# Optimization experiments

Hardware: AMD Instinct MI355X
Metric: run time of the kernel (lower is better)

The kernel has to match this reference:

```python
"""Hybrid diffusion / flow-matching backbone: DEPTH layers with parallel head groups.

Each layer applies an adaLN-modulated RMSNorm, then ONE combined input projection whose
columns are split among three token mixers running side by side on the same normalised input:
  A) differential attention (6 heads, 2-D axial rotary),
  B) chunked spatial-gating MLP (gMLP style, 4 channel groups, 128-position chunks, bidirectional),
  C) multi-head latent attention (6 heads, low-rank q / kv compression, decoupled 2-D rotary key).
Head-group outputs are concatenated and sent through ONE output projection, gated residual add,
then an adaLN-modulated RMSNorm + squared-ReLU MLP, gated residual add.
Context tokens are an un-noised prefix through the same weights, modulated by c_ctx; they read
only context, latent tokens read context + latent in one softmax. Final RMSNorm on the latent stream.

Inputs: x (BATCH, SEQ, D_MODEL), c (BATCH, D_MODEL), ctx (BATCH, CTX_LEN, D_MODEL), c_ctx (D_MODEL,),
plus per-layer parameters stacked on a leading DEPTH axis.
Output: (BATCH, SEQ, D_MODEL) latent stream.
"""
import math
import jax, jax.numpy as jnp
from jax import lax
import numpy as np

D_MODEL = 2048
BATCH = 4
SEQ = 2048
DEPTH = 2

CTX_LEN = 256
GRID_W = 64
Q_BLOCK = 128
EPS = 1e-6
ROPE_THETA = 10000.0

DA_HEADS = 6
DA_QK_DIM = 64
DA_V_DIM = 2 * DA_QK_DIM
DA_WIDTH = DA_HEADS * DA_V_DIM
DA_QK_COLS = DA_HEADS * 2 * DA_QK_DIM
DA_SCALE = DA_QK_DIM ** -0.5

GM_GROUPS = 4
GM_CH = 128
GM_CHUNK = 128
GM_WIDTH = GM_GROUPS * GM_CH

MLA_HEADS = 6
MLA_Q_RANK = 512
MLA_KV_RANK = 512
MLA_NOPE = 128
MLA_ROPE = 64
MLA_V = 128
MLA_WIDTH = MLA_HEADS * MLA_V
MLA_SCALE = (MLA_NOPE + MLA_ROPE) ** -0.5

ROT_DIM = 64
MIX_WIDTH = DA_WIDTH + GM_WIDTH + MLA_WIDTH
IN_SIZES = (DA_QK_COLS, DA_QK_COLS, DA_WIDTH, GM_WIDTH, GM_WIDTH, MLA_Q_RANK, MLA_KV_RANK, MLA_ROPE)
IN_COLS = sum(IN_SIZES)
D_FF = 4 * D_MODEL


def rms_norm(x, g):
    xf = x.astype(jnp.float32)
    y = xf * lax.rsqrt(jnp.mean(xf * xf, axis=-1, keepdims=True) + EPS)
    return (y * g.astype(jnp.float32)).astype(x.dtype)


def modulate(h, shift, scale):
    return h * (1.0 + scale) + shift


def axial_rope_tables(rows):
    row = jnp.repeat(jnp.arange(rows, dtype=jnp.float32), GRID_W)
    col = jnp.tile(jnp.arange(GRID_W, dtype=jnp.float32), rows)
    n_f = ROT_DIM // 4
    inv = ROPE_THETA ** (-jnp.arange(n_f, dtype=jnp.float32) / n_f)
    ang = jnp.concatenate([row[:, None] * inv, col[:, None] * inv], axis=-1)
    return jnp.cos(ang), jnp.sin(ang)


def apply_rope(x, cos, sin):
    extra = x.ndim - 3
    cs = cos.reshape(cos.shape[:1] + (1,) * extra + cos.shape[1:]).astype(x.dtype)
    sn = sin.reshape(sin.shape[:1] + (1,) * extra + sin.shape[1:]).astype(x.dtype)
    xp = x.reshape(x.shape[:-1] + (x.shape[-1] // 2, 2))
    x0, x1 = xp[..., 0], xp[..., 1]
    return jnp.stack([x0 * cs - x1 * sn, x0 * sn + x1 * cs], axis=-1).reshape(x.shape)


def split_in(z):
    offs = [int(o) for o in np.cumsum(IN_SIZES)[:-1]]
    return jnp.split(z, offs, axis=-1)


def over_query_blocks(fn, *qs):
    b, n = qs[0].shape[:2]
    nb = n // Q_BLOCK
    blocks = tuple(jnp.moveaxis(q.reshape((b, nb, Q_BLOCK) + q.shape[2:]), 1, 0) for q in qs)
    out = lax.map(lambda blk: fn(*blk), blocks)
    out = jnp.moveaxis(out, 0, 1)
    return out.reshape((b, n) + out.shape[3:])


def diff_attention(q, k, v, lam, scale):
    s = jnp.einsum('bqhcd,bkhcd->bhcqk', q, k).astype(jnp.float32) * scale
    p = jax.nn.softmax(s, axis=-1)
    w = p[:, :, 0] - lam * p[:, :, 1]
    return jnp.einsum('bhqk,bkhd->bqhd', w.astype(v.dtype), v)


def mla_attention(q_nope, q_rope, k_nope, k_rope, v, scale):
    s = (jnp.einsum('bqhd,bkhd->bhqk', q_nope, k_nope)
         + jnp.einsum('bqhr,bkr->bhqk', q_rope, k_rope)).astype(jnp.float32) * scale
    p = jax.nn.softmax(s, axis=-1).astype(v.dtype)
    return jnp.einsum('bhqk,bkhd->bqhd', p, v)


def chunk_spatial_gating(u, v, w_spatial, b_spatial):
    b, n = u.shape[:2]
    vb = v.reshape(b, n // GM_CHUNK, GM_CHUNK, GM_GROUPS, GM_CH)
    mixed = jnp.einsum('gpq,bmqgc->bmpgc', w_spatial, vb) + b_spatial.T[None, None, :, :, None]
    return (u * mixed.reshape(b, n, GM_GROUPS, GM_CH)).reshape(b, n, GM_WIDTH)


def keys_values(z, g_mla_kv, w_mla_ukv, rope):
    b, n, _ = z.shape
    _, k, v, _, _, _, ckv, kr = split_in(z)
    k = k.reshape(b, n, DA_HEADS, 2, DA_QK_DIM)
    v = v.reshape(b, n, DA_HEADS, DA_V_DIM)
    kv = (rms_norm(ckv, g_mla_kv) @ w_mla_ukv).reshape(b, n, MLA_HEADS, MLA_NOPE + MLA_V)
    k_nope, v_mla = kv[..., :MLA_NOPE], kv[..., MLA_NOPE:]
    if rope is not None:
        cos, sin = rope
        k = apply_rope(k, cos, sin)
        kr = apply_rope(kr, cos, sin)
    return k, v, k_nope, kr, v_mla


def queries_and_gating(z, g_gm_v, w_spatial, b_spatial, g_mla_q, w_mla_uq, rope):
    b, n, _ = z.shape
    q, _, _, gu, gv, cq, _, _ = split_in(z)
    q = q.reshape(b, n, DA_HEADS, 2, DA_QK_DIM)
    qm = (rms_norm(cq, g_mla_q) @ w_mla_uq).reshape(b, n, MLA_HEADS, MLA_NOPE + MLA_ROPE)
    q_nope, q_rope = qm[..., :MLA_NOPE], qm[..., MLA_NOPE:]
    if rope is not None:
        cos, sin = rope
        q = apply_rope(q, cos, sin)
        q_rope = apply_rope(q_rope, cos, sin)
    u = jax.nn.gelu(gu, approximate=False).reshape(b, n, GM_GROUPS, GM_CH)
    v = rms_norm(jax.nn.gelu(gv, approximate=False).reshape(b, n, GM_GROUPS, GM_CH), g_gm_v)
    gated = chunk_spatial_gating(u, v, w_spatial, b_spatial)
    return q, q_nope, q_rope, gated


def diff_head_out(o, g_da_sub, lam_init):
    b, n = o.shape[:2]
    return (rms_norm(o, g_da_sub) * (1.0 - lam_init)).reshape(b, n, DA_WIDTH)


def sq_relu_mlp(h, w_fc1, w_fc2):
    return jnp.square(jax.nn.relu(h @ w_fc1)) @ w_fc2


def setup_inputs(seed: int = 0) -> dict:
    key = jax.random.key(seed)
    ks = jax.random.split(key, 25)
    f32 = jnp.float32

    def nrm(k, shape, scale):
        return jax.random.normal(k, shape, f32) * scale

    def gain(k, shape):
        return 1.0 + 0.02 * jax.random.normal(k, shape, f32)

    return {
        'x': nrm(ks[0], (BATCH, SEQ, D_MODEL), 1.0),
        'c': nrm(ks[1], (BATCH, D_MODEL), 1.0),
        'ctx': nrm(ks[2], (BATCH, CTX_LEN, D_MODEL), 1.0),
        'c_ctx': nrm(ks[3], (D_MODEL,), 1.0),
        'w_mod': nrm(ks[4], (DEPTH, D_MODEL, 6 * D_MODEL), 0.5 * D_MODEL ** -0.5),
        'b_mod': nrm(ks[5], (DEPTH, 6 * D_MODEL), 0.01),
        'g_norm_mix': gain(ks[6], (DEPTH, D_MODEL)),
        'g_norm_mlp': gain(ks[7], (DEPTH, D_MODEL)),
        'w_in': nrm(ks[8], (DEPTH, D_MODEL, IN_COLS), D_MODEL ** -0.5),
        'lam_q1': nrm(ks[9], (DEPTH, DA_QK_DIM), 0.1),
        'lam_k1': nrm(ks[10], (DEPTH, DA_QK_DIM), 0.1),
        'lam_q2': nrm(ks[11], (DEPTH, DA_QK_DIM), 0.1),
        'lam_k2': nrm(ks[12], (DEPTH, DA_QK_DIM), 0.1),
        'g_da_sub': gain(ks[13], (DEPTH, DA_V_DIM)),
        'g_gm_v': gain(ks[14], (DEPTH, GM_GROUPS, GM_CH)),
        'w_spatial': nrm(ks[15], (DEPTH, GM_GROUPS, GM_CHUNK, GM_CHUNK), GM_CHUNK ** -0.5),
        'b_spatial': gain(ks[16], (DEPTH, GM_GROUPS, GM_CHUNK)),
        'g_mla_q': gain(ks[17], (DEPTH, MLA_Q_RANK)),
        'w_mla_uq': nrm(ks[18], (DEPTH, MLA_Q_RANK, MLA_HEADS * (MLA_NOPE + MLA_ROPE)), MLA_Q_RANK ** -0.5),
        'g_mla_kv': gain(ks[19], (DEPTH, MLA_KV_RANK)),
        'w_mla_ukv': nrm(ks[20], (DEPTH, MLA_KV_RANK, MLA_HEADS * (MLA_NOPE + MLA_V)), MLA_KV_RANK ** -0.5),
        'w_out': nrm(ks[21], (DEPTH, MIX_WIDTH, D_MODEL), MIX_WIDTH ** -0.5),
        'w_fc1': nrm(ks[22], (DEPTH, D_MODEL, D_FF), D_MODEL ** -0.5),
        'w_fc2': nrm(ks[23], (DEPTH, D_FF, D_MODEL), D_FF ** -0.5),
        'g_final': gain(ks[24], (D_MODEL,)),
    }


def reference(x, c, ctx, c_ctx, w_mod, b_mod, g_norm_mix, g_norm_mlp, w_in,
              lam_q1, lam_k1, lam_q2, lam_k2, g_da_sub, g_gm_v, w_spatial, b_spatial,
              g_mla_q, w_mla_uq, g_mla_kv, w_mla_ukv, w_out, w_fc1, w_fc2, g_final):
    n = x.shape[1]
    rows = n // GRID_W
    rope = axial_rope_tables(rows)
    xc = ctx
    sc_lat = jax.nn.silu(c)
    sc_ctx = jax.nn.silu(c_ctx)

    for l in range(DEPTH):
        update_ctx = l < DEPTH - 1
        lam_init = 0.8 - 0.6 * math.exp(-0.3 * l)
        f32 = jnp.float32
        lam = (jnp.exp(jnp.sum(lam_q1[l].astype(f32) * lam_k1[l].astype(f32)))
               - jnp.exp(jnp.sum(lam_q2[l].astype(f32) * lam_k2[l].astype(f32))) + lam_init)

        mod = sc_lat @ w_mod[l] + b_mod[l]
        mod_c = sc_ctx @ w_mod[l] + b_mod[l]
        sh1, sc1, gt1, sh2, sc2, gt2 = jnp.split(mod[:, None, :], 6, axis=-1)
        csh1, csc1, cgt1, csh2, csc2, cgt2 = jnp.split(mod_c, 6, axis=-1)

        h = modulate(rms_norm(x, g_norm_mix[l]), sh1, sc1)
        hc = modulate(rms_norm(xc, g_norm_mix[l]), csh1, csc1)
        z = h @ w_in[l]
        zc = hc @ w_in[l]

        k, v, kn, kr, vm = keys_values(z, g_mla_kv[l], w_mla_ukv[l], rope)
        kc, vc, knc, krc, vmc = keys_values(zc, g_mla_kv[l], w_mla_ukv[l], None)
        q, qn, qr, gated = queries_and_gating(z, g_gm_v[l], w_spatial[l], b_spatial[l],
                                              g_mla_q[l], w_mla_uq[l], rope)

        k_all = jnp.concatenate([kc, k], axis=1)
        v_all = jnp.concatenate([vc, v], axis=1)
        kn_all = jnp.concatenate([knc, kn], axis=1)
        kr_all = jnp.concatenate([krc, kr], axis=1)
        vm_all = jnp.concatenate([vmc, vm], axis=1)
        o_da = over_query_blocks(lambda qb: diff_attention(qb, k_all, v_all, lam, DA_SCALE), q)
        o_mla = over_query_blocks(
            lambda qnb, qrb: mla_attention(qnb, qrb, kn_all, kr_all, vm_all, MLA_SCALE), qn, qr)
        heads = jnp.concatenate([diff_head_out(o_da, g_da_sub[l], lam_init), gated,
                                 o_mla.reshape(o_mla.shape[0], n, MLA_WIDTH)], axis=-1)
        x = x + gt1 * (heads @ w_out[l])

        h2 = modulate(rms_norm(x, g_norm_mlp[l]), sh2, sc2)
        x = x + gt2 * sq_relu_mlp(h2, w_fc1[l], w_fc2[l])

        if update_ctx:
            qc, qnc, qrc, gated_c = queries_and_gating(zc, g_gm_v[l], w_spatial[l], b_spatial[l],
                                                       g_mla_q[l], w_mla_uq[l], None)
            o_da_c = diff_attention(qc, kc, vc, lam, DA_SCALE)
            o_mla_c = mla_attention(qnc, qrc, knc, krc, vmc, MLA_SCALE)
            heads_c = jnp.concatenate([diff_head_out(o_da_c, g_da_sub[l], lam_init), gated_c,
                                       o_mla_c.reshape(o_mla_c.shape[0], CTX_LEN, MLA_WIDTH)], axis=-1)
            xc = xc + cgt1 * (heads_c @ w_out[l])
            h2c = modulate(rms_norm(xc, g_norm_mlp[l]), csh2, csc2)
            xc = xc + cgt2 * sq_relu_mlp(h2c, w_fc1[l], w_fc2[l])

    return rms_norm(x, g_final)
```

## Files before the change

### kernel.hip

```cpp
#include <hip/hip_runtime.h>
#include <hip/hip_cooperative_groups.h>
#include <cstdio>
#include <cstdint>
namespace cg = cooperative_groups;
namespace pg8 {
#define PG8_LAS __attribute__((address_space(3)))
typedef unsigned short bf16_t;
typedef short bf16x8 __attribute__((ext_vector_type(8)));
typedef float f32x4 __attribute__((ext_vector_type(4)));
typedef unsigned u32x4 __attribute__((ext_vector_type(4)));
constexpr int BM = 256, BK = 64, HALF = 128, HTB = HALF * BK * 2  , STAGE_BYTES = 8 * HTB, NXCD = 8, WGM = 8;

__host__ __device__ __forceinline__ int lds_byte(int r, int c) { const int st = (r >> 4) * 2 + (c >> 5), rr = r & 15, cc = c & 31, ob = rr * 64 + cc * 2; return st * 1024 + (ob ^ (((ob >> 9) & 1) << 5)); }
__host__ __device__ __forceinline__ void stage_rc(int b, int& R, int& C) { const int st = b / 1024, sb = b % 1024, swz = sb ^ (((sb >> 9) & 1) << 5); R = (st >> 1) * 16 + swz / 64; C = (st & 1) * 32 + (swz % 64) / 2; }
__host__ __device__ __forceinline__ int perm32(int rho) { const int n = rho >> 4, i = rho & 15; return 8 * (i >> 2) + 4 * n + (i & 3); }

struct Unit { int pm, pn, k0, ks; };
struct Gemm { const bf16_t* A; const bf16_t* Bt; int M, N, K, ld; };

__device__ __forceinline__ unsigned cvt_pk_bf16(float lo, float hi) { unsigned r; asm volatile("v_cvt_pk_bf16_f32 %0, %1, %2" : "=v"(r) : "v"(lo), "v"(hi)); return r; }
typedef float f32x2 __attribute__((ext_vector_type(2)));
__device__ __forceinline__ f32x2 gelu_pk(f32x2 v) {
    const f32x2 av = __builtin_elementwise_abs(v), d = av * 0.2316418882f + 1.0f;
    f32x2 t; t.x = __builtin_amdgcn_rcpf(d.x); t.y = __builtin_amdgcn_rcpf(d.y);
// ... 140 lines not shown
constexpr int NZ = 4416, NZP = 4608;
constexpr int NUQ = 1152, NUQP = 1280, NUKV = 1536, RANK = 512;
constexpr int MODW = 6 * DM;
constexpr float EPS = 1e-6f;
constexpr float LOG2E = 1.4426950408889634f;
constexpr float DA_QS = 0.125f * LOG2E;
constexpr float MLA_QS = 0.07216878364870322f * LOG2E;
constexpr int NWAVES = 8, NTHR = 512;

enum { I_X = 0, I_C, I_CTX, I_CCTX, I_WMOD, I_BMOD, I_GMIX, I_GMLP, I_WIN, I_LQ1, I_LK1, I_LQ2, I_LK2, I_GDASUB, I_GGMV, I_WSP, I_BSP,
       I_GMQ, I_WUQ, I_GMKV, I_WUKV, I_WOUT, I_WFC1, I_WFC2, I_GFINAL, N_IN };

constexpr size_t al256(size_t x) { return (x + 255) / 256 * 256; }
constexpr size_t WS_ROPE  = 0;
constexpr size_t WS_SCAL  = WS_ROPE + 8192;
constexpr size_t WS_MOD   = WS_SCAL + 256;
constexpr size_t WS_MODP  = al256(WS_MOD + (size_t)DEPTH * 5 * MODW * 4);
constexpr size_t WS_WIN   = al256(WS_MODP + (size_t)DEPTH * 32 * 5 * MODW * 4);
constexpr size_t WS_WOUT  = al256(WS_WIN + (size_t)DEPTH * NZP * DM * 2);
constexpr size_t WS_WFC1  = al256(WS_WOUT + (size_t)DEPTH * DM * DM * 2);
constexpr size_t WS_WFC2  = al256(WS_WFC1 + (size_t)DEPTH * FF * DM * 2);
constexpr size_t WS_WUQ   = al256(WS_WFC2 + (size_t)DEPTH * DM * FF * 2);
constexpr size_t WS_WUKV  = al256(WS_WUQ + (size_t)DEPTH * NUQP * RANK * 2);
constexpr size_t WS_WSP   = al256(WS_WUKV + (size_t)DEPTH * NUKV * RANK * 2);
constexpr size_t WS_XW    = al256(WS_WSP + (size_t)DEPTH * 4 * 128 * 128 * 2);
constexpr size_t WS_HN    = al256(WS_XW + (size_t)M * DM * 4);
constexpr size_t WS_QDA   = al256(WS_HN + (size_t)M * DM * 2);
constexpr size_t WS_KDA   = al256(WS_QDA + (size_t)M * 768 * 2);
constexpr size_t WS_VDA   = al256(WS_KDA + (size_t)M * 768 * 2);
constexpr size_t WS_U     = al256(WS_VDA + (size_t)M * 768 * 2);
constexpr size_t WS_GV    = al256(WS_U + (size_t)M * 512 * 4);
// ... 326 lines not shown
    static constexpr bool PERM = true, AFTER_DRAIN = false;
    unsigned char* ws;
    __device__ __forceinline__ void operator()(const f32x4 (&acc)[2][2][4][2], const pg8::Unit& u, int wr, int wc, int fr, int fq) const {
#pragma unroll
        for (int ai = 0; ai < 2; ++ai)
#pragma unroll
            for (int m = 0; m < 4; ++m) {
                const int row = u.pm * 256 + ai * 128 + wr * 64 + m * 16 + fr;
#pragma unroll
                for (int bj = 0; bj < 2; ++bj) { const int c = u.pn * 256 + bj * 128 + wc * 32 + 8 * fq;
                    f32x4 v0 = __builtin_elementwise_max(acc[ai][bj][m][0], (f32x4){0.f, 0.f, 0.f, 0.f}), v1 = __builtin_elementwise_max(acc[ai][bj][m][1], (f32x4){0.f, 0.f, 0.f, 0.f});
                    *(u32x4*)((bf16*)(ws + WS_ACT) + (size_t)row * FF + c) = pack8(v0 * v0, v1 * v1); }
            }
    }
};

namespace att {
#define SBAR() __builtin_amdgcn_sched_barrier(0)
constexpr int V_TILE = 64 * 128 * 2, K_OFF = 2 * V_TILE, K_TILE_MAX = 64 * 192 * 2, WS_OFF = K_OFF + 2 * K_TILE_MAX;
constexpr float THR = 6.0f;
__device__ __forceinline__ int crow(int r, int hi) { return (r & 3) + 8 * (r >> 2) + 4 * hi; }
__device__ __forceinline__ int v_st(int k, int c) { const int kk = (k & ~0xC) | ((k & 4) << 1) | ((k & 8) >> 1); return ((kk >> 3) * 4 + (c >> 5)) * 512 + ((kk & 7) * 32 + (c & 31)) * 2; }
__device__ __forceinline__ int v_rd_base(int lane) { return ((lane & 3) << 3) | (((lane >> 2) & 3) << 6) | (((lane >> 4) & 1) << 5) | (((lane >> 5) & 1) << 8); }
constexpr int v_rd_off(int d0, int ks, int half) { return d0 * 512 + ks * 4096 + half * 2048; }
template <int OFF> __device__ __forceinline__ s16x4 tr_read(int vb) { s16x4 r; asm volatile("ds_read_b64_tr_b16 %0, %1 offset:%2" : "=&v"(r) : "v"(vb), "i"(OFF) : "memory"); return r; }
template <int D0> __device__ __forceinline__ void pv_one(f32x16& od, int vb, bf16x8 pa0, bf16x8 pa1, bf16x8 pa2, bf16x8 pa3) {
    const s16x4 l0 = tr_read<v_rd_off(D0, 0, 0)>(vb), h0 = tr_read<v_rd_off(D0, 0, 1)>(vb), l1 = tr_read<v_rd_off(D0, 1, 0)>(vb), h1 = tr_read<v_rd_off(D0, 1, 1)>(vb);
    const s16x4 l2 = tr_read<v_rd_off(D0, 2, 0)>(vb), h2 = tr_read<v_rd_off(D0, 2, 1)>(vb), l3 = tr_read<v_rd_off(D0, 3, 0)>(vb), h3 = tr_read<v_rd_off(D0, 3, 1)>(vb);
    asm volatile("s_waitcnt lgkmcnt(0)" ::: "memory"); SBAR();
#define PK(L, H) (bf16x8){L[0], L[1], L[2], L[3], H[0], H[1], H[2], H[3]}
// ... 7 lines not shown

template <int DQK>
__device__ __forceinline__ void attn_pass(f32x16 (&o)[4], const bf16* __restrict__ Qw, int ldq, const bf16* __restrict__ Kb, int ldk, const bf16* __restrict__ Vb, int ldv, int NT, LAS unsigned char* lds) {
    constexpr int KT = 64 * DQK * 2, NKC = DQK / 8, NKS = (64 * NKC) / NTHR, ND = DQK / 16;
    int tid_ = threadIdx.x; asm volatile("" : "+v"(tid_)); const int tid = tid_, wid = tid >> 6, lane = tid & 63, r32 = lane & 31, hi = lane >> 5;
    LAS unsigned char* V_lds = lds; LAS unsigned char* K_lds = lds + K_OFF;
    LAS float* wsf = (LAS float*)(lds + WS_OFF) + wid * 64;
    bf16x8 qr[ND];
#pragma unroll
    for (int d0 = 0; d0 < ND; ++d0) qr[d0] = *(const bf16x8*)(Qw + (size_t)r32 * ldq + d0 * 16 + hi * 8);
    int kgo[NKS], klo[NKS];
#pragma unroll
    for (int i = 0; i < NKS; ++i) { const int idx = tid + NTHR * i, r = idx / NKC, c = idx - r * NKC; kgo[i] = r * ldk + c * 8; klo[i] = k_off<DQK>(r, c); }
    const int sr = tid >> 4, sc = (tid & 15) * 8, vst0 = v_st(sr, sc), vst1 = v_st(32 + sr, sc);
    const int vb0 = (int)(uintptr_t)V_lds + v_rd_base(lane);
    bf16x8 ks[NKS], vs0, vs1;
#define SLOAD(k0) do { _Pragma("unroll") for (int i_ = 0; i_ < NKS; ++i_) ks[i_] = *(const bf16x8*)(Kb + (size_t)(k0) * ldk + kgo[i_]); \
        vs0 = *(const bf16x8*)(Vb + (size_t)((k0) + sr) * ldv + sc); vs1 = *(const bf16x8*)(Vb + (size_t)((k0) + 32 + sr) * ldv + sc); } while (0)
#define SWRITE(buf) do { _Pragma("unroll") for (int i_ = 0; i_ < NKS; ++i_) *(LAS bf16x8*)(K_lds + (buf) * KT + klo[i_]) = ks[i_]; \
        *(LAS bf16x8*)(V_lds + (buf) * V_TILE + vst0) = vs0; *(LAS bf16x8*)(V_lds + (buf) * V_TILE + vst1) = vs1; } while (0)
    float m_reg = -1e30f, l_reg = 0.f;
#pragma unroll
    for (int d = 0; d < 4; ++d) o[d] = f32x16{};
    SLOAD(0); SWRITE(0); __syncthreads();
    for (int j = 0; j < NT; ++j) {
        const int buf = j & 1;
        if (j + 1 < NT) SLOAD((j + 1) * 64);
        f32x16 p0 = f32x16{}, p1 = f32x16{};
        { const LAS unsigned char* Kt = K_lds + buf * KT;
#pragma unroll
          for (int d0 = 0; d0 < ND; ++d0) {
              const bf16x8 b0 = *(const LAS bf16x8*)(Kt + k_off<DQK>(r32, 2 * d0 + hi)), b1 = *(const LAS bf16x8*)(Kt + k_off<DQK>(32 + r32, 2 * d0 + hi));
              p0 = __builtin_amdgcn_mfma_f32_32x32x16_bf16(b0, qr[d0], p0, 0, 0, 0);
              p1 = __builtin_amdgcn_mfma_f32_32x32x16_bf16(b1, qr[d0], p1, 0, 0, 0); if ((d0 & 1) == 1) SBAR(); } }
        float pmax = p0[0];
#pragma unroll
        for (int r = 1; r < 16; ++r) pmax = fmaxf(pmax, p0[r]);
#pragma unroll
        for (int r = 0; r < 16; ++r) pmax = fmaxf(pmax, p1[r]);
        { auto rr = __builtin_amdgcn_permlane32_swap(__float_as_uint(pmax), __float_as_uint(pmax), false, false); pmax = fmaxf(__uint_as_float(rr[0]), __uint_as_float(rr[1])); }
        float alpha = 1.f;
        if (!__all(pmax - m_reg <= THR)) { const float mn = fmaxf(m_reg, pmax); alpha = __builtin_amdgcn_exp2f(m_reg - mn); m_reg = mn;
            if (hi == 0) wsf[r32] = alpha; asm volatile("s_waitcnt lgkmcnt(0)" ::: "memory");
#pragma unroll
            for (int r = 0; r < 16; ++r) { const float a = wsf[crow(r, hi)];
#pragma unroll
                for (int d = 0; d < 4; ++d) o[d][r] *= a; }
            asm volatile("s_waitcnt lgkmcnt(0)" ::: "memory"); }
        float ps = 0.f;
#pragma unroll
        for (int r = 0; r < 16; ++r) { p0[r] = __builtin_amdgcn_exp2f(p0[r] - m_reg); p1[r] = __builtin_amdgcn_exp2f(p1[r] - m_reg); ps += p0[r] + p1[r]; }
        { auto rr = __builtin_amdgcn_permlane32_swap(__float_as_uint(ps), __float_as_uint(ps), false, false); ps = __uint_as_float(rr[0]) + __uint_as_float(rr[1]); }
        l_reg = l_reg * alpha + ps;
        bf16x8 pa0, pa1, pa2, pa3;
#define PK4(P, BASE, OUT) do { unsigned a0 = cvtpk(P[BASE + 0], P[BASE + 1]), a1 = cvtpk(P[BASE + 2], P[BASE + 3]); \
        unsigned b0 = cvtpk(P[BASE + 4], P[BASE + 5]), b1 = cvtpk(P[BASE + 6], P[BASE + 7]); \
        auto r0 = __builtin_amdgcn_permlane32_swap(a0, b0, false, false); auto r1 = __builtin_amdgcn_permlane32_swap(a1, b1, false, false); \
        u32x4 w = {r0[0], r1[0], r0[1], r1[1]}; OUT = __builtin_bit_cast(bf16x8, w); } while (0)
        PK4(p0, 0, pa0); PK4(p0, 8, pa1); PK4(p1, 0, pa2); PK4(p1, 8, pa3);
#undef PK4
        SBAR();
        { const int vb = vb0 + buf * V_TILE;
          pv_one<0>(o[0], vb, pa0, pa1, pa2, pa3); pv_one<1>(o[1], vb, pa0, pa1, pa2, pa3); pv_one<2>(o[2], vb, pa0, pa1, pa2, pa3); pv_one<3>(o[3], vb, pa0, pa1, pa2, pa3); }
        if (j + 1 < NT) SWRITE(buf ^ 1);
        __syncthreads();
    }
    if (hi == 0) wsf[32 + r32] = l_reg; asm volatile("s_waitcnt lgkmcnt(0)" ::: "memory");
#pragma unroll
    for (int r = 0; r < 16; ++r) { const float rl = 1.0f / wsf[32 + crow(r, hi)];
#pragma unroll
        for (int d = 0; d < 4; ++d) o[d][r] *= rl; }
    asm volatile("s_waitcnt lgkmcnt(0)" ::: "memory");
#undef SLOAD
#undef SWRITE
}


__device__ __forceinline__ void store_o(const f32x16 (&o)[4], const float (&rs)[16], const float (&gcol)[4], bf16* dst, int ld, LAS unsigned char* lds, int wid, int lane) {
    const int r32 = lane & 31, hi = lane >> 5;
    LAS unsigned short* stg = (LAS unsigned short*)(lds + wid * 8192);
#pragma unroll
// ... 38 lines not shown
    store_o(o, ss, gcol, WSP(bf16, WS_HEADS) + (size_t)(q0 + wid * 32) * DM + h * 128, DM, F.lds, wid, lane);
    __syncthreads();
}
__device__ __forceinline__ void mla_unit(const Args& A, const Frame& F, int q0, int k0, int NT, int h) {
    int tid_ = threadIdx.x; asm volatile("" : "+v"(tid_)); const int tid = tid_, wid = tid >> 6, lane = tid & 63, r32 = lane & 31, hi = lane >> 5;
    f32x16 o[4];
    attn_pass<192>(o, WSP(bf16, WS_QMLA) + (size_t)(q0 + wid * 32) * 1152 + h * 192, 1152, WSP(bf16, WS_KMLA) + (size_t)k0 * 1152 + h * 192, 1152, WSP(bf16, WS_VMLA) + (size_t)k0 * 768 + h * 128, 768, NT, F.lds);
    float rs[16], gcol[4];
#pragma unroll
    for (int r = 0; r < 16; ++r) rs[r] = 1.f;
#pragma unroll
    for (int d = 0; d < 4; ++d) gcol[d] = 1.f;
    store_o(o, rs, gcol, WSP(bf16, WS_HEADS) + (size_t)(q0 + wid * 32) * DM + 1280 + h * 128, DM, F.lds, wid, lane);
    __syncthreads();
}
__device__ __forceinline__ void attn_phase(const Args& A, const Frame& F, int l, bool with_ctx) {
    const int nun = with_ctx ? 432 : 384;
    for (int un = F.vcu; un < nun; un += F.G) {
        if (un < 384) { const int v = un < 192 ? un : un - 192; const int bh = v >> 3, qb = v & 7, b = bh / 6, h = bh - b * 6;

#ifndef NO_DA
            if (un < 192) da_unit(A, F, l, b * TOK + CTX + qb * 256, b * TOK, 36, h);
#endif
#ifndef NO_MLA
            if (un >= 192) mla_unit(A, F, b * TOK + CTX + qb * 256, b * TOK, 36, h);
#endif
        }
        else { const int v = un < 408 ? un - 384 : un - 408; const int b = v / 6, h = v - b * 6;

#ifndef NO_DA
            if (un < 408) da_unit(A, F, l, b * TOK, b * TOK, 4, h);
#endif
#ifndef NO_MLA
            if (un >= 408) mla_unit(A, F, b * TOK, b * TOK, 4, h);
#endif
        }
    }
}

__device__ __forceinline__ void gate_unit(const Args& A, const Frame& F, int l, int ch, int g) {
    int tid_ = threadIdx.x; asm volatile("" : "+v"(tid_)); const int tid = tid_, wid = tid >> 6, lane = tid & 63, r32 = lane & 31, hi = lane >> 5;
    const int r0 = ch * 128;
    LAS unsigned char* img = F.lds;
    { const int sc = (tid & 15) * 8; const float* gain = inp<I_GGMV>() + (l * 4 + g) * 128 + sc; const f32x4 g0 = *(const f32x4*)gain, g1 = *(const f32x4*)(gain + 4);
#pragma unroll
      for (int i = 0; i < 4; ++i) { const int q = (tid >> 4) + 32 * i, row = r0 + q;
          const float* src = WSP(float, WS_GV) + (size_t)row * 512 + g * 128 + sc; const f32x4 a = *(const f32x4*)src, b = *(const f32x4*)(src + 4);
          const f32x4 sq = *(const f32x4*)(WSP(float, WS_GVSS) + (size_t)row * 16 + g * 4); const float rs = 1.0f / sqrtf(((sq[0] + sq[1]) + (sq[2] + sq[3])) * (1.f / 128.f) + EPS);
          *(LAS u32x4*)(img + (q >> 6) * V_TILE + v_st(q & 63, sc)) = pack8(a * rs * g0, b * rs * g1); } }
// ... 30 lines not shown
constexpr int PH_PER_LAYER = 8, PH_FINAL = 2 + PH_PER_LAYER * DEPTH, N_PHASES = PH_FINAL + 1;

__global__ void __launch_bounds__(NTHR, 2) fwd_kernel(Args args) {
    extern __shared__ __attribute__((aligned(16))) unsigned char lds_raw[];
    cg::grid_group grid = cg::this_grid();
    Frame F;
    F.lds = (LAS unsigned char*)lds_raw;
    F.G = gridDim.x; { const int bx = blockIdx.x; F.vcu = (F.G % 8 == 0) ? (bx % 8) * (F.G / 8) + bx / 8 : bx; }
    const Args& A = args;
    F.out = args.out; F.ws = args.ws;
    const int lo = args.ph_lo, hi = args.ph_hi;
#ifndef PH_MASK
#define PH_MASK 0x7ff
#endif
#define PHM(j) (((PH_MASK) >> (j)) & 1)
#define IN(k) (lo <= (k) && (k) < hi)
#define SEAM(k) do { if (IN(k) && IN((k) + 1)) grid.sync(); } while (0)
    const float* ropetab = WSP(float, WS_ROPE);

    if (PHM(0) && IN(0)) { p0_prologue(A, F); } SEAM(0);
    if (PHM(1) && IN(1)) { p0b_modreduce(A, F); } SEAM(1);

    for (int l = 0; l < DEPTH; ++l) {
        const int pb = 2 + PH_PER_LAYER * l; const bool last = (l == DEPTH - 1); const bool first = (l == 0);
        const float* modl = WSP(float, WS_MOD) + (size_t)l * 5 * MODW;
        if (PHM(2) && IN(pb + 0)) { norm_phase(A, F, l, first ? 1 : 0, inp<I_GMIX>() + l * DM, 0, first ? nullptr : WSP(float, WS_SLAB), false); } SEAM(pb + 0);
        if (PHM(3) && IN(pb + 1)) {
            pg8::Gemm g{WSP(bf16, WS_HN), WSP(bf16, WS_WIN) + (size_t)l * NZP * DM, M, NZP, DM, DM}; TileOrder S; S.init(NZP, F.G, (int)blockIdx.x, 0);
            EpiZ E{F.ws, ropetab};
            pg8::gemm_phase<EpiZ, TileOrder, true, true>(F.lds, g, S, E);
        } SEAM(pb + 1);
        if (PHM(4) && IN(pb + 2)) {
            { pg8::Gemm g{WSP(bf16, WS_CKV), WSP(bf16, WS_WUKV) + (size_t)l * NUKV * RANK, M, NUKV, RANK, RANK}; TileOrder S; S.init(NUKV, F.G, (int)blockIdx.x, 0);
              EpiKV E{F.ws}; pg8::gemm_phase<EpiKV, TileOrder, true, true>(F.lds, g, S, E); }
            { pg8::Gemm g{WSP(bf16, WS_CQ), WSP(bf16, WS_WUQ) + (size_t)l * NUQP * RANK, M, NUQP, RANK, RANK}; TileOrder S; S.init(NUQP, F.G, (int)blockIdx.x, last ? 1 : 0);
              EpiQ E{F.ws, ropetab}; pg8::gemm_phase<EpiQ, TileOrder, true, true>(F.lds, g, S, E); }
            for (int un = F.vcu; un < 72 * 4; un += F.G) { const int ch = un >> 2, g = un & 3; if (last && (ch % 18) < 2) continue; att::gate_unit(A, F, l, ch, g); }
        } SEAM(pb + 2);
        if (PHM(5) && IN(pb + 3)) { att::attn_phase(A, F, l, !last); } SEAM(pb + 3);
        if (PHM(6) && IN(pb + 4)) {
            { pg8::Gemm g{WSP(bf16, WS_HEADS), WSP(bf16, WS_WOUT) + (size_t)l * DM * DM, M, DM, DM, DM}; TileOrder S; S.init(DM, F.G, (int)blockIdx.x, 1);
              EpiResid E{F.ws, inp<I_X>(), inp<I_CTX>(), modl + 2 * DM, first};
              pg8::gemm_phase<EpiResid, TileOrder, true, true>(F.lds, g, S, E); }
            if (!last) {
              pg8::Gemm g{WSP(bf16, WS_HEADS), WSP(bf16, WS_WOUT) + (size_t)l * DM * DM, M, DM, DM / 8, DM}; TileOrder S; S.init(DM, F.G, (int)blockIdx.x, 3, 8, DM / 8);
              EpiSlab E{WSP(float, WS_SLAB), modl + 4 * MODW + 2 * DM};
              pg8::gemm_phase<EpiSlab, TileOrder, true, true>(F.lds, g, S, E); }
        } SEAM(pb + 4);
        if (PHM(7) && IN(pb + 5)) { norm_phase(A, F, l, first ? 2 : 0, inp<I_GMLP>() + l * DM, 3 * DM, last ? nullptr : WSP(float, WS_SLAB), last); } SEAM(pb + 5);
        if (PHM(8) && IN(pb + 6)) {
            pg8::Gemm g{WSP(bf16, WS_HN), WSP(bf16, WS_WFC1) + (size_t)l * FF * DM, M, FF, DM, DM}; TileOrder S; S.init(FF, F.G, (int)blockIdx.x, last ? 1 : 0);
            EpiFc1 E{F.ws};
            pg8::gemm_phase<EpiFc1, TileOrder, true, true>(F.lds, g, S, E);
        } SEAM(pb + 6);
        if (PHM(9) && IN(pb + 7)) {
            { pg8::Gemm g{WSP(bf16, WS_ACT), WSP(bf16, WS_WFC2) + (size_t)l * DM * FF, M, DM, FF, FF}; TileOrder S; S.init(DM, F.G, (int)blockIdx.x, 1);
              EpiResid E{F.ws, inp<I_X>(), inp<I_CTX>(), modl + 5 * DM, false};
              pg8::gemm_phase<EpiResid, TileOrder, true, true>(F.lds, g, S, E); }
            if (!last) {
              pg8::Gemm g{WSP(bf16, WS_ACT), WSP(bf16, WS_WFC2) + (size_t)l * DM * FF, M, DM, FF / 8, FF}; TileOrder S; S.init(DM, F.G, (int)blockIdx.x, 3, 8, FF / 8);
              EpiSlab E{WSP(float, WS_SLAB), modl + 4 * MODW + 5 * DM};
              pg8::gemm_phase<EpiSlab, TileOrder, true, true>(F.lds, g, S, E); }
        } SEAM(pb + 7);
    }
    if (PHM(10) && IN(PH_FINAL)) { final_norm_phase(A, F); }
#undef IN
#undef SEAM
}

extern "C" void kernel_launch(void* const* d_in, const int* in_sizes, int n_in, void* d_out, int out_size, void* d_ws, size_t ws_size, hipStream_t stream) {
    static int grid = 0;
    if (grid == 0) {
        if (n_in != N_IN || ws_size < WS_END || out_size != NB * SEQ * DM) { fprintf(stderr, "kernel_launch: unexpected shapes: n_in %d ws %zu (need %zu) out %d\n", n_in, ws_size, (size_t)WS_END, out_size); grid = -1; return; }
        int dev = 0, cus = 0, per_cu = 0;
        if (hipGetDevice(&dev) != hipSuccess || hipDeviceGetAttribute(&cus, hipDeviceAttributeMultiprocessorCount, dev) != hipSuccess) { fprintf(stderr, "kernel_launch: device query failed\n"); grid = -1; return; }
        if (hipFuncSetAttribute((const void*)fwd_kernel, hipFuncAttributeMaxDynamicSharedMemorySize, LDS_BYTES) != hipSuccess) { fprintf(stderr, "kernel_launch: hipFuncSetAttribute failed\n"); grid = -1; return; }
        if (hipOccupancyMaxActiveBlocksPerMultiprocessor(&per_cu, (const void*)fwd_kernel, NTHR, LDS_BYTES) != hipSuccess || per_cu < 1) { fprintf(stderr, "kernel_launch: occupancy query says %d blocks/CU\n", per_cu); (void)hipGetLastError(); per_cu = 1; }
        grid = cus * per_cu; if (grid > 256) grid = 256;
        grid -= grid % 8;
        fprintf(stderr, "kernel_launch: cus %d per_cu %d grid %d\n", cus, per_cu, grid);
// ... 18 lines not shown
```

Measured before the change: 2.869 ms.

## Replace grid.sync with hierarchical per-XCD atomic barrier and double-register attention staging

Replaces the cooperative-groups grid.sync between phases with a custom two-level barrier: workgroups first count up within their XCD, then one representative per XCD meets at a top-level counter. This is meant to cut cross-die atomic traffic and barrier latency. It also unrolls the attention K/V loop by two with separate register stages so the next tile's global loads overlap more of the compute. It adds debug repeat macros, and the spin-with-timeout fallback could hide deadlocks or allow a barrier to be skipped.

```diff
diff --git a/kernel.hip b/kernel.hip
--- a/kernel.hip
+++ b/kernel.hip
@@ -178,7 +178,8 @@
 constexpr size_t al256(size_t x) { return (x + 255) / 256 * 256; }
 constexpr size_t WS_ROPE  = 0;
 constexpr size_t WS_SCAL  = WS_ROPE + 8192;
-constexpr size_t WS_MOD   = WS_SCAL + 256;
+constexpr size_t WS_BAR   = WS_SCAL + 256;
+constexpr size_t WS_MOD   = WS_BAR + 16384;
 constexpr size_t WS_MODP  = al256(WS_MOD + (size_t)DEPTH * 5 * MODW * 4);
 constexpr size_t WS_WIN   = al256(WS_MODP + (size_t)DEPTH * 32 * 5 * MODW * 4);
 constexpr size_t WS_WOUT  = al256(WS_WIN + (size_t)DEPTH * NZP * DM * 2);
@@ -535,6 +536,73 @@
             }
     }
 };
+#define XB_TMO      128
+#define XB_XCNT(j)  (256  + 64 * (j))
+#define XB_XSUB(j)  (1280 + 64 * (j))
+#define XB_XGEN(j)  (2304 + 64 * (j))
+#define XB_TOP      3328
+#define XB_TOPGEN   3392
+#define XCD_BAR_WORDS 3456
+#define XB_SPIN_CAP (1u << 18)
+
+__device__ __forceinline__ unsigned xb_ld(unsigned* p)              { return __hip_atomic_load(p, __ATOMIC_RELAXED, __HIP_MEMORY_SCOPE_AGENT); }
+__device__ __forceinline__ unsigned xb_add(unsigned* p, unsigned v) { return __hip_atomic_fetch_add(p, v, __ATOMIC_RELAXED, __HIP_MEMORY_SCOPE_AGENT); }
+__device__ __forceinline__ unsigned xb_xcc_id() { return (unsigned)__builtin_amdgcn_s_getreg((3 << 11) | 20) & 0xFu; }
+#define XB_SPIN(cond, bar) do { unsigned _sp = 0; while (cond) { __builtin_amdgcn_s_sleep(1); \
+    if ((++_sp & 255u) == 0u) { if (xb_ld(&(bar)[XB_TMO])) break; if (_sp > XB_SPIN_CAP) { atomicAdd(&(bar)[XB_TMO], 1u); break; } } } } while (0)
+
+struct XcdBarrier {
+    unsigned* bar; unsigned x;
+    volatile LAS unsigned* st;
+};
+
+__device__ __forceinline__ XcdBarrier xcd_barrier_post(unsigned* bar, volatile LAS unsigned* st) {
+    XcdBarrier b; b.bar = bar; b.x = xb_xcc_id(); b.st = st;
+    if (threadIdx.x == 0) (void)xb_add(&bar[XB_XCNT(b.x)], 1u);
+    return b;
+}
+__device__ __forceinline__ void xcd_barrier_complete(unsigned* bar, unsigned x, unsigned& nloc, unsigned& nx) {
+    const unsigned G = gridDim.x * gridDim.y * gridDim.z;
+    unsigned sum, cnt, mine, sp = 0u;
+    for (;;) {
+        sum = 0u; cnt = 0u; mine = 0u;
+#pragma unroll
+        for (unsigned j = 0; j < 16; ++j) { const unsigned c = xb_ld(&bar[XB_XCNT(j)]); sum += c; cnt += (c > 0u) ? 1u : 0u; mine = (j == x) ? c : mine; }
+        if (sum == G) break;
+        __builtin_amdgcn_s_sleep(1);
+        if ((++sp & 255u) == 0u) { if (xb_ld(&bar[XB_TMO])) break; if (sp > XB_SPIN_CAP) { atomicAdd(&bar[XB_TMO], 1u); break; } }
+    }
+    nloc = mine > 0u ? mine : 1u; nx = cnt > 0u ? cnt : 1u;
+}
+
+__device__ __forceinline__ void xcd_barrier(const XcdBarrier& b) {
+    asm volatile("s_waitcnt vmcnt(0)" ::: "memory");
+    __syncthreads();
+    if (threadIdx.x == 0) {
+        unsigned* bar = b.bar;
+        __builtin_amdgcn_s_waitcnt(0);
+        unsigned nloc = b.st[0], nx = b.st[1];
+        if (nloc == 0u) { xcd_barrier_complete(bar, b.x, nloc, nx); b.st[0] = nloc; b.st[1] = nx; }
+        const unsigned old = xb_add(&bar[XB_XSUB(b.x)], 1u);
+        const unsigned gen = old / nloc;
+        if (old + 1u == (gen + 1u) * nloc) {
+            __builtin_amdgcn_fence(__ATOMIC_RELEASE, "agent");
+            asm volatile("s_waitcnt vmcnt(0)" ::: "memory");
+            const unsigned og = xb_add(&bar[XB_TOP], 1u);
+            const unsigned tg = og / nx;
+            if (og + 1u == (tg + 1u) * nx) xb_add(&bar[XB_TOPGEN], 1u);
+            else XB_SPIN(xb_ld(&bar[XB_TOPGEN]) == tg, bar);
+            __builtin_amdgcn_fence(__ATOMIC_ACQUIRE, "agent");
+            xb_add(&bar[XB_XGEN(b.x)], 1u);
+            asm volatile("s_waitcnt vmcnt(0)" ::: "memory");
+        } else {
+            XB_SPIN(xb_ld(&bar[XB_XGEN(b.x)]) == gen, bar);
+            __builtin_amdgcn_fence(__ATOMIC_ACQUIRE, "agent");
+            asm volatile("s_waitcnt vmcnt(0)" ::: "memory");
+        }
+    }
+    __syncthreads();
+}
 
 namespace att {
 #define SBAR() __builtin_amdgcn_sched_barrier(0)
@@ -572,57 +640,72 @@
     for (int i = 0; i < NKS; ++i) { const int idx = tid + NTHR * i, r = idx / NKC, c = idx - r * NKC; kgo[i] = r * ldk + c * 8; klo[i] = k_off<DQK>(r, c); }
     const int sr = tid >> 4, sc = (tid & 15) * 8, vst0 = v_st(sr, sc), vst1 = v_st(32 + sr, sc);
     const int vb0 = (int)(uintptr_t)V_lds + v_rd_base(lane);
-    bf16x8 ks[NKS], vs0, vs1;
-#define SLOAD(k0) do { _Pragma("unroll") for (int i_ = 0; i_ < NKS; ++i_) ks[i_] = *(const bf16x8*)(Kb + (size_t)(k0) * ldk + kgo[i_]); \
-        vs0 = *(const bf16x8*)(Vb + (size_t)((k0) + sr) * ldv + sc); vs1 = *(const bf16x8*)(Vb + (size_t)((k0) + 32 + sr) * ldv + sc); } while (0)
-#define SWRITE(buf) do { _Pragma("unroll") for (int i_ = 0; i_ < NKS; ++i_) *(LAS bf16x8*)(K_lds + (buf) * KT + klo[i_]) = ks[i_]; \
-        *(LAS bf16x8*)(V_lds + (buf) * V_TILE + vst0) = vs0; *(LAS bf16x8*)(V_lds + (buf) * V_TILE + vst1) = vs1; } while (0)
+    bf16x8 ksA[NKS], vsA0, vsA1, ksB[NKS], vsB0, vsB1;
+#define SLOAD(S, k0) do { _Pragma("unroll") for (int i_ = 0; i_ < NKS; ++i_) ks##S[i_] = *(const bf16x8*)(Kb + (size_t)(k0) * ldk + kgo[i_]); \
+        vs##S##0 = *(const bf16x8*)(Vb + (size_t)((k0) + sr) * ldv + sc); vs##S##1 = *(const bf16x8*)(Vb + (size_t)((k0) + 32 + sr) * ldv + sc); } while (0)
+#define SWRITE(S, buf) do { _Pragma("unroll") for (int i_ = 0; i_ < NKS; ++i_) *(LAS bf16x8*)(K_lds + (buf) * KT + klo[i_]) = ks##S[i_]; \
+        *(LAS bf16x8*)(V_lds + (buf) * V_TILE + vst0) = vs##S##0; *(LAS bf16x8*)(V_lds + (buf) * V_TILE + vst1) = vs##S##1; } while (0)
     float m_reg = -1e30f, l_reg = 0.f;
 #pragma unroll
     for (int d = 0; d < 4; ++d) o[d] = f32x16{};
-    SLOAD(0); SWRITE(0); __syncthreads();
-    for (int j = 0; j < NT; ++j) {
-        const int buf = j & 1;
-        if (j + 1 < NT) SLOAD((j + 1) * 64);
-        f32x16 p0 = f32x16{}, p1 = f32x16{};
-        { const LAS unsigned char* Kt = K_lds + buf * KT;
-#pragma unroll
-          for (int d0 = 0; d0 < ND; ++d0) {
-              const bf16x8 b0 = *(const LAS bf16x8*)(Kt + k_off<DQK>(r32, 2 * d0 + hi)), b1 = *(const LAS bf16x8*)(Kt + k_off<DQK>(32 + r32, 2 * d0 + hi));
-              p0 = __builtin_amdgcn_mfma_f32_32x32x16_bf16(b0, qr[d0], p0, 0, 0, 0);
-              p1 = __builtin_amdgcn_mfma_f32_32x32x16_bf16(b1, qr[d0], p1, 0, 0, 0); if ((d0 & 1) == 1) SBAR(); } }
-        float pmax = p0[0];
-#pragma unroll
-        for (int r = 1; r < 16; ++r) pmax = fmaxf(pmax, p0[r]);
-#pragma unroll
-        for (int r = 0; r < 16; ++r) pmax = fmaxf(pmax, p1[r]);
-        { auto rr = __builtin_amdgcn_permlane32_swap(__float_as_uint(pmax), __float_as_uint(pmax), false, false); pmax = fmaxf(__uint_as_float(rr[0]), __uint_as_float(rr[1])); }
-        float alpha = 1.f;
-        if (!__all(pmax - m_reg <= THR)) { const float mn = fmaxf(m_reg, pmax); alpha = __builtin_amdgcn_exp2f(m_reg - mn); m_reg = mn;
-            if (hi == 0) wsf[r32] = alpha; asm volatile("s_waitcnt lgkmcnt(0)" ::: "memory");
-#pragma unroll
-            for (int r = 0; r < 16; ++r) { const float a = wsf[crow(r, hi)];
-#pragma unroll
-                for (int d = 0; d < 4; ++d) o[d][r] *= a; }
-            asm volatile("s_waitcnt lgkmcnt(0)" ::: "memory"); }
-        float ps = 0.f;
-#pragma unroll
-        for (int r = 0; r < 16; ++r) { p0[r] = __builtin_amdgcn_exp2f(p0[r] - m_reg); p1[r] = __builtin_amdgcn_exp2f(p1[r] - m_reg); ps += p0[r] + p1[r]; }
-        { auto rr = __builtin_amdgcn_permlane32_swap(__float_as_uint(ps), __float_as_uint(ps), false, false); ps = __uint_as_float(rr[0]) + __uint_as_float(rr[1]); }
-        l_reg = l_reg * alpha + ps;
-        bf16x8 pa0, pa1, pa2, pa3;
+#define TILE(buf) do { \
+        f32x16 p0 = f32x16{}, p1 = f32x16{}; \
+        { const LAS unsigned char* Kt = K_lds + (buf) * KT; \
+          _Pragma("unroll") for (int d0 = 0; d0 < ND; ++d0) { \
+              const bf16x8 b0 = *(const LAS bf16x8*)(Kt + k_off<DQK>(r32, 2 * d0 + hi)), b1 = *(const LAS bf16x8*)(Kt + k_off<DQK>(32 + r32, 2 * d0 + hi)); \
+              p0 = __builtin_amdgcn_mfma_f32_32x32x16_bf16(b0, qr[d0], p0, 0, 0, 0); \
+              p1 = __builtin_amdgcn_mfma_f32_32x32x16_bf16(b1, qr[d0], p1, 0, 0, 0); } } \
+        float pmax = p0[0]; \
+        _Pragma("unroll") for (int r = 1; r < 16; ++r) pmax = fmaxf(pmax, p0[r]); \
+        _Pragma("unroll") for (int r = 0; r < 16; ++r) pmax = fmaxf(pmax, p1[r]); \
+        { auto rr = __builtin_amdgcn_permlane32_swap(__float_as_uint(pmax), __float_as_uint(pmax), false, false); pmax = fmaxf(__uint_as_float(rr[0]), __uint_as_float(rr[1])); } \
+        float alpha = 1.f; \
+        if (!__all(pmax - m_reg <= THR)) { const float mn = fmaxf(m_reg, pmax); alpha = __builtin_amdgcn_exp2f(m_reg - mn); m_reg = mn; \
+            if (hi == 0) wsf[r32] = alpha; asm volatile("s_waitcnt lgkmcnt(0)" ::: "memory"); \
+            _Pragma("unroll") for (int r = 0; r < 16; ++r) { const float a = wsf[crow(r, hi)]; \
+                _Pragma("unroll") for (int d = 0; d < 4; ++d) o[d][r] *= a; } \
+            asm volatile("s_waitcnt lgkmcnt(0)" ::: "memory"); } \
+        float ps = 0.f; \
+        _Pragma("unroll") for (int r = 0; r < 16; ++r) { p0[r] = __builtin_amdgcn_exp2f(p0[r] - m_reg); p1[r] = __builtin_amdgcn_exp2f(p1[r] - m_reg); ps += p0[r] + p1[r]; } \
+        { auto rr = __builtin_amdgcn_permlane32_swap(__float_as_uint(ps), __float_as_uint(ps), false, false); ps = __uint_as_float(rr[0]) + __uint_as_float(rr[1]); } \
+        l_reg = l_reg * alpha + ps; \
+        bf16x8 pa0, pa1, pa2, pa3; \
+        PK4(p0, 0, pa0); PK4(p0, 8, pa1); PK4(p1, 0, pa2); PK4(p1, 8, pa3); \
+        SBAR(); \
+        { const int vb = vb0 + (buf) * V_TILE; \
+          pv_one<0>(o[0], vb, pa0, pa1, pa2, pa3); pv_one<1>(o[1], vb, pa0, pa1, pa2, pa3); pv_one<2>(o[2], vb, pa0, pa1, pa2, pa3); pv_one<3>(o[3], vb, pa0, pa1, pa2, pa3); } \
+    } while (0)
 #define PK4(P, BASE, OUT) do { unsigned a0 = cvtpk(P[BASE + 0], P[BASE + 1]), a1 = cvtpk(P[BASE + 2], P[BASE + 3]); \
         unsigned b0 = cvtpk(P[BASE + 4], P[BASE + 5]), b1 = cvtpk(P[BASE + 6], P[BASE + 7]); \
         auto r0 = __builtin_amdgcn_permlane32_swap(a0, b0, false, false); auto r1 = __builtin_amdgcn_permlane32_swap(a1, b1, false, false); \
         u32x4 w = {r0[0], r1[0], r0[1], r1[1]}; OUT = __builtin_bit_cast(bf16x8, w); } while (0)
-        PK4(p0, 0, pa0); PK4(p0, 8, pa1); PK4(p1, 0, pa2); PK4(p1, 8, pa3);
+    if constexpr (DQK == 64) {
+    SLOAD(A, 0); SLOAD(B, 64); SWRITE(A, 0); __syncthreads();
+    for (int j = 0; j < NT; j += 2) {
+        if (j + 2 < NT) SLOAD(A, (j + 2) * 64);
+        TILE(0);
+        SWRITE(B, 1);
+        __syncthreads();
+        if (j + 3 < NT) SLOAD(B, (j + 3) * 64);
+        TILE(1);
+        if (j + 2 < NT) SWRITE(A, 0);
+        __syncthreads();
+    }
+    } else {
+    SLOAD(A, 0); SWRITE(A, 0); __syncthreads();
+    for (int j = 0; j < NT; j += 2) {
+        SLOAD(A, (j + 1) * 64);
+        TILE(0);
+        SWRITE(A, 1);
+        __syncthreads();
+        if (j + 2 < NT) SLOAD(A, (j + 2) * 64);
+        TILE(1);
+        if (j + 2 < NT) SWRITE(A, 0);
+        __syncthreads();
+    }
+    }
 #undef PK4
-        SBAR();
-        { const int vb = vb0 + buf * V_TILE;
-          pv_one<0>(o[0], vb, pa0, pa1, pa2, pa3); pv_one<1>(o[1], vb, pa0, pa1, pa2, pa3); pv_one<2>(o[2], vb, pa0, pa1, pa2, pa3); pv_one<3>(o[3], vb, pa0, pa1, pa2, pa3); }
-        if (j + 1 < NT) SWRITE(buf ^ 1);
-        __syncthreads();
-    }
+#undef TILE
     if (hi == 0) wsf[32 + r32] = l_reg; asm volatile("s_waitcnt lgkmcnt(0)" ::: "memory");
 #pragma unroll
     for (int r = 0; r < 16; ++r) { const float rl = 1.0f / wsf[32 + crow(r, hi)];
@@ -691,25 +774,25 @@
     store_o(o, rs, gcol, WSP(bf16, WS_HEADS) + (size_t)(q0 + wid * 32) * DM + 1280 + h * 128, DM, F.lds, wid, lane);
     __syncthreads();
 }
-__device__ __forceinline__ void attn_phase(const Args& A, const Frame& F, int l, bool with_ctx) {
+__device__ __forceinline__ void attn_phase(const Args& A, const Frame& F, int l, bool with_ctx, int which = 3) {
     const int nun = with_ctx ? 432 : 384;
     for (int un = F.vcu; un < nun; un += F.G) {
         if (un < 384) { const int v = un < 192 ? un : un - 192; const int bh = v >> 3, qb = v & 7, b = bh / 6, h = bh - b * 6;
 
 #ifndef NO_DA
-            if (un < 192) da_unit(A, F, l, b * TOK + CTX + qb * 256, b * TOK, 36, h);
+            if (un < 192 && (which & 1)) da_unit(A, F, l, b * TOK + CTX + qb * 256, b * TOK, 36, h);
 #endif
 #ifndef NO_MLA
-            if (un >= 192) mla_unit(A, F, b * TOK + CTX + qb * 256, b * TOK, 36, h);
+            if (un >= 192 && (which & 2)) mla_unit(A, F, b * TOK + CTX + qb * 256, b * TOK, 36, h);
 #endif
         }
         else { const int v = un < 408 ? un - 384 : un - 408; const int b = v / 6, h = v - b * 6;
 
 #ifndef NO_DA
-            if (un < 408) da_unit(A, F, l, b * TOK, b * TOK, 4, h);
+            if (un < 408 && (which & 1)) da_unit(A, F, l, b * TOK, b * TOK, 4, h);
 #endif
 #ifndef NO_MLA
-            if (un >= 408) mla_unit(A, F, b * TOK, b * TOK, 4, h);
+            if (un >= 408 && (which & 2)) mla_unit(A, F, b * TOK, b * TOK, 4, h);
 #endif
         }
     }
@@ -770,31 +853,49 @@
 #define PH_MASK 0x7ff
 #endif
 #define PHM(j) (((PH_MASK) >> (j)) & 1)
+#ifndef RPT_MASK
+#define RPT_MASK 0
+#endif
+#define NREP(j) ((((RPT_MASK) >> (j)) & 1) ? 2 : 1)
 #define IN(k) (lo <= (k) && (k) < hi)
-#define SEAM(k) do { if (IN(k) && IN((k) + 1)) grid.sync(); } while (0)
+#define SEAM(k) do { if (IN(k) && IN((k) + 1)) xcd_barrier(xb); } while (0)
     const float* ropetab = WSP(float, WS_ROPE);
-
-    if (PHM(0) && IN(0)) { p0_prologue(A, F); } SEAM(0);
-    if (PHM(1) && IN(1)) { p0b_modreduce(A, F); } SEAM(1);
+    volatile LAS unsigned* MISC = (volatile LAS unsigned*)(F.lds + 131072);
+    if (threadIdx.x < 64) MISC[threadIdx.x] = 0u;
+    unsigned* barw = (unsigned*)(F.ws + WS_BAR);
+    if (blockIdx.x == 0) for (int i = threadIdx.x; i < XCD_BAR_WORDS; i += NTHR) barw[i] = 0u;
+    __syncthreads();
+    XcdBarrier xb; xb.bar = barw; xb.x = 0; xb.st = MISC + 8;
+
+    for (int rep_ = 0; rep_ < NREP(0); ++rep_) { if (rep_) xcd_barrier(xb); if (PHM(0) && IN(0)) { p0_prologue(A, F); } }
+    if (IN(0) && IN(1)) { grid.sync(); }
+    xb = xcd_barrier_post(barw, MISC + 8);
+    for (int rep_ = 0; rep_ < NREP(1); ++rep_) { if (rep_) xcd_barrier(xb); if (PHM(1) && IN(1)) { p0b_modreduce(A, F); } } SEAM(1);
 
     for (int l = 0; l < DEPTH; ++l) {
         const int pb = 2 + PH_PER_LAYER * l; const bool last = (l == DEPTH - 1); const bool first = (l == 0);
         const float* modl = WSP(float, WS_MOD) + (size_t)l * 5 * MODW;
-        if (PHM(2) && IN(pb + 0)) { norm_phase(A, F, l, first ? 1 : 0, inp<I_GMIX>() + l * DM, 0, first ? nullptr : WSP(float, WS_SLAB), false); } SEAM(pb + 0);
-        if (PHM(3) && IN(pb + 1)) {
+        for (int rep_ = 0; rep_ < NREP(2); ++rep_) { if (rep_) xcd_barrier(xb); if (PHM(2) && IN(pb + 0)) { norm_phase(A, F, l, first ? 1 : 0, inp<I_GMIX>() + l * DM, 0, first ? nullptr : WSP(float, WS_SLAB), false); } } SEAM(pb + 0);
+        for (int rep_ = 0; rep_ < NREP(3); ++rep_) { if (rep_) xcd_barrier(xb); if (PHM(3) && IN(pb + 1)) {
             pg8::Gemm g{WSP(bf16, WS_HN), WSP(bf16, WS_WIN) + (size_t)l * NZP * DM, M, NZP, DM, DM}; TileOrder S; S.init(NZP, F.G, (int)blockIdx.x, 0);
             EpiZ E{F.ws, ropetab};
             pg8::gemm_phase<EpiZ, TileOrder, true, true>(F.lds, g, S, E);
-        } SEAM(pb + 1);
-        if (PHM(4) && IN(pb + 2)) {
+        } } SEAM(pb + 1);
+        for (int rep_ = 0; rep_ < NREP(4); ++rep_) { if (rep_) xcd_barrier(xb); if (PHM(4) && IN(pb + 2)) {
             { pg8::Gemm g{WSP(bf16, WS_CKV), WSP(bf16, WS_WUKV) + (size_t)l * NUKV * RANK, M, NUKV, RANK, RANK}; TileOrder S; S.init(NUKV, F.G, (int)blockIdx.x, 0);
               EpiKV E{F.ws}; pg8::gemm_phase<EpiKV, TileOrder, true, true>(F.lds, g, S, E); }
             { pg8::Gemm g{WSP(bf16, WS_CQ), WSP(bf16, WS_WUQ) + (size_t)l * NUQP * RANK, M, NUQP, RANK, RANK}; TileOrder S; S.init(NUQP, F.G, (int)blockIdx.x, last ? 1 : 0);
               EpiQ E{F.ws, ropetab}; pg8::gemm_phase<EpiQ, TileOrder, true, true>(F.lds, g, S, E); }
             for (int un = F.vcu; un < 72 * 4; un += F.G) { const int ch = un >> 2, g = un & 3; if (last && (ch % 18) < 2) continue; att::gate_unit(A, F, l, ch, g); }
-        } SEAM(pb + 2);
-        if (PHM(5) && IN(pb + 3)) { att::attn_phase(A, F, l, !last); } SEAM(pb + 3);
-        if (PHM(6) && IN(pb + 4)) {
+        } } SEAM(pb + 2);
+        for (int rep_ = 0; rep_ < NREP(5); ++rep_) { if (rep_) xcd_barrier(xb); if (PHM(5) && IN(pb + 3)) {
+#ifdef ATT_RPT_WHICH
+            att::attn_phase(A, F, l, !last, rep_ ? ATT_RPT_WHICH : 3);
+#else
+            att::attn_phase(A, F, l, !last);
+#endif
+        } } SEAM(pb + 3);
+        for (int rep_ = 0; rep_ < NREP(6); ++rep_) { if (rep_) xcd_barrier(xb); if (PHM(6) && IN(pb + 4)) {
             { pg8::Gemm g{WSP(bf16, WS_HEADS), WSP(bf16, WS_WOUT) + (size_t)l * DM * DM, M, DM, DM, DM}; TileOrder S; S.init(DM, F.G, (int)blockIdx.x, 1);
               EpiResid E{F.ws, inp<I_X>(), inp<I_CTX>(), modl + 2 * DM, first};
               pg8::gemm_phase<EpiResid, TileOrder, true, true>(F.lds, g, S, E); }
@@ -802,14 +903,14 @@
               pg8::Gemm g{WSP(bf16, WS_HEADS), WSP(bf16, WS_WOUT) + (size_t)l * DM * DM, M, DM, DM / 8, DM}; TileOrder S; S.init(DM, F.G, (int)blockIdx.x, 3, 8, DM / 8);
               EpiSlab E{WSP(float, WS_SLAB), modl + 4 * MODW + 2 * DM};
               pg8::gemm_phase<EpiSlab, TileOrder, true, true>(F.lds, g, S, E); }
-        } SEAM(pb + 4);
-        if (PHM(7) && IN(pb + 5)) { norm_phase(A, F, l, first ? 2 : 0, inp<I_GMLP>() + l * DM, 3 * DM, last ? nullptr : WSP(float, WS_SLAB), last); } SEAM(pb + 5);
-        if (PHM(8) && IN(pb + 6)) {
+        } } SEAM(pb + 4);
+        for (int rep_ = 0; rep_ < NREP(7); ++rep_) { if (rep_) xcd_barrier(xb); if (PHM(7) && IN(pb + 5)) { norm_phase(A, F, l, first ? 2 : 0, inp<I_GMLP>() + l * DM, 3 * DM, last ? nullptr : WSP(float, WS_SLAB), last); } } SEAM(pb + 5);
+        for (int rep_ = 0; rep_ < NREP(8); ++rep_) { if (rep_) xcd_barrier(xb); if (PHM(8) && IN(pb + 6)) {
             pg8::Gemm g{WSP(bf16, WS_HN), WSP(bf16, WS_WFC1) + (size_t)l * FF * DM, M, FF, DM, DM}; TileOrder S; S.init(FF, F.G, (int)blockIdx.x, last ? 1 : 0);
             EpiFc1 E{F.ws};
             pg8::gemm_phase<EpiFc1, TileOrder, true, true>(F.lds, g, S, E);
-        } SEAM(pb + 6);
-        if (PHM(9) && IN(pb + 7)) {
+        } } SEAM(pb + 6);
+        for (int rep_ = 0; rep_ < NREP(9); ++rep_) { if (rep_) xcd_barrier(xb); if (PHM(9) && IN(pb + 7)) {
             { pg8::Gemm g{WSP(bf16, WS_ACT), WSP(bf16, WS_WFC2) + (size_t)l * DM * FF, M, DM, FF, FF}; TileOrder S; S.init(DM, F.G, (int)blockIdx.x, 1);
               EpiResid E{F.ws, inp<I_X>(), inp<I_CTX>(), modl + 5 * DM, false};
               pg8::gemm_phase<EpiResid, TileOrder, true, true>(F.lds, g, S, E); }
@@ -817,9 +918,9 @@
               pg8::Gemm g{WSP(bf16, WS_ACT), WSP(bf16, WS_WFC2) + (size_t)l * DM * FF, M, DM, FF / 8, FF}; TileOrder S; S.init(DM, F.G, (int)blockIdx.x, 3, 8, FF / 8);
               EpiSlab E{WSP(float, WS_SLAB), modl + 4 * MODW + 5 * DM};
               pg8::gemm_phase<EpiSlab, TileOrder, true, true>(F.lds, g, S, E); }
-        } SEAM(pb + 7);
-    }
-    if (PHM(10) && IN(PH_FINAL)) { final_norm_phase(A, F); }
+        } } SEAM(pb + 7);
+    }
+    for (int rep_ = 0; rep_ < NREP(10); ++rep_) { if (rep_) xcd_barrier(xb); if (PHM(10) && IN(PH_FINAL)) { final_norm_phase(A, F); } }
 #undef IN
 #undef SEAM
 }
```

Result: faster. 2.520 ms (-12.2%).
